# Optimization experiments

Measured on AMD Instinct MI355X. Metric: run time of the kernel, lower is better.

The kernel has to match this reference:

```python
import math
import jax, jax.numpy as jnp
from jax import lax
import numpy as np

D_MODEL = 1024
BATCH = 2
SEQ = 8192
DEPTH = 2
DEC_BATCH = 128
DEC_SEQ = 4
PAST_LEN = 2048
PAGE_SIZE = 128

MIX_W = D_MODEL
ML_W = MIX_W // 2
ML_HEADS = 4
ML_HD = ML_W // ML_HEADS
ML_CHUNK = 64
NSA_W = MIX_W - ML_W
NSA_HEADS = 8
NSA_HD = NSA_W // NSA_HEADS
KV_HEADS = 2
Q_PER_KV = NSA_HEADS // KV_HEADS
KV_W = KV_HEADS * NSA_HD
CMP_BLOCK = 32
CMP_STRIDE = 16
CMP_HIDDEN = 256
SEL_BLOCK = 64
N_SELECT = 16
WINDOW = 512
Q_BLOCK = 128
NUM_BUCKETS = 32
REL_MAX_DIST = 128
D_FF = 4 * D_MODEL
ALPHA = (2 * DEPTH) ** 0.25
BETA = (8 * DEPTH) ** -0.25
LN_EPS = 1e-5
NEG = -1e30
FORCE = 1e9
IN_SIZES = (ML_W, ML_W, ML_W, ML_W, ML_HEADS, ML_HEADS, NSA_W, KV_W, KV_W, KV_W, KV_W, KV_W, KV_W, 3 * NSA_HEADS)
N_IN = sum(IN_SIZES)


def layer_norm(x, g, b):
    xf = x.astype(jnp.float32)
    mu = xf.mean(-1, keepdims=True)
    var = jnp.square(xf - mu).mean(-1, keepdims=True)
    return ((xf - mu) * lax.rsqrt(var + LN_EPS) * g + b).astype(x.dtype)


def head_norm(h, g):
    mu = h.mean(-1, keepdims=True)
    var = jnp.square(h - mu).mean(-1, keepdims=True)
    return (h - mu) * lax.rsqrt(var + LN_EPS) * g.reshape(ML_HEADS, ML_HD).astype(jnp.float32)


def rel_bucket(dist):
    n = jnp.maximum(dist, 0)
    max_exact = NUM_BUCKETS // 2
    nf = jnp.maximum(n, 1).astype(jnp.float32)
    large = max_exact + (jnp.log(nf / max_exact) / math.log(REL_MAX_DIST / max_exact)
                         * (NUM_BUCKETS - max_exact)).astype(jnp.int32)
    large = jnp.minimum(large, NUM_BUCKETS - 1)
    return jnp.where(n < max_exact, n, large)


def masked_softmax(s, mask):
    return jax.nn.softmax(jnp.where(mask, s, NEG), axis=-1) * mask


def mlstm_chunk(carry, inputs):
    C, n, m0 = carry
    q, k, v, ig, lf = inputs
    T = q.shape[1]
    F = jnp.cumsum(lf, axis=1)
    m = F + jnp.maximum(m0[:, None], lax.cummax(ig - F, axis=1))
    causal = (jnp.arange(T)[:, None] >= jnp.arange(T)[None, :])[None, :, :, None]
    log_d = F[:, :, None] - F[:, None, :] + ig[:, None, :] - m[:, :, None]
    dmat = jnp.exp(jnp.where(causal, log_d, NEG))
    w = jnp.einsum('bthd,bshd->btsh', q, k) * dmat
    decay = jnp.exp(F + m0[:, None] - m)
    num = jnp.einsum('btsh,bshd->bthd', w, v) + jnp.einsum('bthk,bhkv->bthv', q, C) * decay[..., None]
    den = w.sum(axis=2) + jnp.einsum('bthk,bhk->bth', q, n) * decay
    h = num / jnp.maximum(jnp.abs(den), jnp.exp(-m))[..., None]
    m_end = m[:, -1]
    f_end = F[:, -1]
    w_end = jnp.exp(f_end[:, None] - F + ig - m_end[:, None])
    carry_decay = jnp.exp(f_end + m0 - m_end)
    C_new = carry_decay[..., None, None] * C + jnp.einsum('bth,bthk,bthv->bhkv', w_end, k, v)
    n_new = carry_decay[..., None] * n + jnp.einsum('bth,bthk->bhk', w_end, k)
    return (C_new, n_new, m_end), h


def mlstm_prompt(q, k, v, ig, lf):
    B, S = q.shape[0], q.shape[1]
    nc = S // ML_CHUNK
    chunks = tuple(a.reshape(B, nc, ML_CHUNK, *a.shape[2:]).swapaxes(0, 1) for a in (q, k, v, ig, lf))
    carry0 = (jnp.zeros((B, ML_HEADS, ML_HD, ML_HD), jnp.float32),
              jnp.zeros((B, ML_HEADS, ML_HD), jnp.float32),
              jnp.zeros((B, ML_HEADS), jnp.float32))
    carry, h = lax.scan(mlstm_chunk, carry0, chunks)
    return h.swapaxes(0, 1).reshape(B, S, ML_HEADS, ML_HD), carry


def mlstm_sample(q, k, v, ig, lf, C, n, m):
    carry = (C.astype(jnp.float32), n.astype(jnp.float32), m.astype(jnp.float32))
    carry, h = mlstm_chunk(carry, (q, k, v, ig, lf))
    return h, carry


def compress_kv(kv, pe, w1, w2):
    L = kv.shape[1]
    n_cmp = (L - CMP_BLOCK) // CMP_STRIDE + 1
    idx = (jnp.arange(n_cmp) * CMP_STRIDE)[:, None] + jnp.arange(CMP_BLOCK)[None, :]
    blocks = kv[:, idx] + pe.transpose(1, 0, 2)[:, :, None, :]
    w1r = w1.reshape(2, CMP_BLOCK, NSA_HD, CMP_HIDDEN)
    hid = jax.nn.gelu(jnp.einsum('bncsgd,scdh->bnsgh', blocks, w1r))
    return jnp.einsum('bnsgh,shd->bnsgd', hid, w2)


def nsa_attend(q, qpos, kc, vc, ks, vs, kw, vw, wpos, gates, rel_bias):
    B, T = q.shape[0], q.shape[1]
    scale = NSA_HD ** -0.5
    tbl = rel_bias.reshape(NUM_BUCKETS, KV_HEADS, Q_PER_KV)
    n_cmp = kc.shape[1]
    c_start = jnp.arange(n_cmp) * CMP_STRIDE
    dist_c = qpos[:, None] - (c_start + CMP_BLOCK - 1)[None, :]
    bias_c = tbl[rel_bucket(dist_c)].transpose(0, 2, 3, 1)[None]
    s_c = jnp.einsum('btgrd,bngd->btgrn', q, kc).astype(jnp.float32) * scale + bias_c
    p_c = masked_softmax(s_c, (dist_c >= 0)[None, :, None, None, :])
    o_c = jnp.einsum('btgrn,bngd->btgrd', p_c.astype(vc.dtype), vc)
    n_sel = ks.shape[1] // SEL_BLOCK
    s_start = jnp.arange(n_sel) * SEL_BLOCK
    cover = ((c_start[:, None] < s_start[None, :] + SEL_BLOCK)
             & (c_start[:, None] + CMP_BLOCK > s_start[None, :])).astype(jnp.float32)
    imp = jnp.einsum('btgrn,nj->btgj', p_c, cover)
    cur = qpos // SEL_BLOCK
    jb = jnp.arange(n_sel)
    forced = (jb[None] == 0) | (jb[None] == cur[:, None]) | (jb[None] == cur[:, None] - 1)
    future = s_start[None, :] > qpos[:, None]
    score = jnp.where(forced[None, :, None, :], FORCE, jnp.where(future[None, :, None, :], -FORCE, imp))
    n_top = min(N_SELECT, n_sel)
    _, top = lax.top_k(score, n_top)
    pos = (top[..., None] * SEL_BLOCK + jnp.arange(SEL_BLOCK)).reshape(B, T, KV_HEADS, n_top * SEL_BLOCK)
    bi = jnp.arange(B)[:, None, None, None]
    gi = jnp.arange(KV_HEADS)[None, None, :, None]
    k_sel = ks[bi, pos, gi]
    v_sel = vs[bi, pos, gi]
    dist_s = qpos[None, :, None, None] - pos
    bias_s = tbl.transpose(1, 0, 2)[gi, rel_bucket(dist_s)]
    s_s = jnp.einsum('btgrd,btgkd->btgrk', q, k_sel).astype(jnp.float32) * scale + jnp.swapaxes(bias_s, -1, -2)
    p_s = masked_softmax(s_s, (dist_s >= 0)[:, :, :, None, :])
    o_s = jnp.einsum('btgrk,btgkd->btgrd', p_s.astype(v_sel.dtype), v_sel)
    dist_w = qpos[:, None] - wpos[None, :]
    valid_w = ((dist_w >= 0) & (dist_w < WINDOW) & (wpos[None, :] >= 0))[None, :, None, None, :]
    bias_w = tbl[rel_bucket(dist_w)].transpose(0, 2, 3, 1)[None]
    s_w = jnp.einsum('btgrd,bwgd->btgrw', q, kw).astype(jnp.float32) * scale + bias_w
    p_w = masked_softmax(s_w, valid_w)
    o_w = jnp.einsum('btgrw,bwgd->btgrd', p_w.astype(vw.dtype), vw)
    return gates[..., 0:1] * o_c + gates[..., 1:2] * o_s + gates[..., 2:3] * o_w


def nsa_prompt(q, kv_c, kv_s, kv_w, gates, pe, w1, w2, rel_bias):
    B, S = q.shape[0], q.shape[1]
    ckv = compress_kv(kv_c, pe, w1, w2)
    kwp = jnp.pad(kv_w, ((0, 0), (WINDOW, 0), (0, 0), (0, 0), (0, 0)))

    def query_block(blk):
        t0 = blk * Q_BLOCK
        qpos = t0 + jnp.arange(Q_BLOCK)
        kw = lax.dynamic_slice_in_dim(kwp, t0, WINDOW + Q_BLOCK, axis=1)
        wpos = t0 - WINDOW + jnp.arange(WINDOW + Q_BLOCK)
        return nsa_attend(lax.dynamic_slice_in_dim(q, t0, Q_BLOCK, axis=1), qpos,
                          ckv[:, :, 0], ckv[:, :, 1], kv_s[:, :, 0], kv_s[:, :, 1],
                          kw[:, :, 0], kw[:, :, 1], wpos,
                          lax.dynamic_slice_in_dim(gates, t0, Q_BLOCK, axis=1), rel_bias)

    o = lax.map(query_block, jnp.arange(S // Q_BLOCK))
    o = jnp.moveaxis(o, 0, 1).reshape(B, S, KV_HEADS, Q_PER_KV, NSA_HD)
    win = min(WINDOW, S)
    return o, (kv_c, kv_s, kv_w[:, S - win:])


def gather_pages(pool, page_table):
    rows = pool[page_table]
    return rows.reshape(page_table.shape[0], page_table.shape[1] * PAGE_SIZE, *pool.shape[2:])


def nsa_sample(q, kv_c, kv_s, kv_w, gates, pool_c, pool_s, win_buf, page_table, pe, w1, w2, rel_bias):
    T = q.shape[1]
    past = page_table.shape[1] * PAGE_SIZE
    full_c = jnp.concatenate([gather_pages(pool_c, page_table), kv_c], axis=1)
    ckv = compress_kv(full_c, pe, w1, w2)
    full_s = jnp.concatenate([gather_pages(pool_s, page_table), kv_s], axis=1)
    pad = -full_s.shape[1] % SEL_BLOCK
    full_s = jnp.pad(full_s, ((0, 0), (0, pad), (0, 0), (0, 0), (0, 0)))
    kw_all = jnp.concatenate([win_buf, kv_w], axis=1)
    wb = win_buf.shape[1]
    wpos = past - wb + jnp.arange(wb + T)
    qpos = past + jnp.arange(T)
    o = nsa_attend(q, qpos, ckv[:, :, 0], ckv[:, :, 1], full_s[:, :, 0], full_s[:, :, 1],
                   kw_all[:, :, 0], kw_all[:, :, 1], wpos, gates, rel_bias)
    return o, (kv_c, kv_s, kw_all[:, -wb:])


def trunk_layer(x, c, w_ada, b_ada, w_in, b_gate, ml_norm_g, w_out, ln_g, ln_b, w_up, w_down, mlstm_fn, nsa_fn):
    B, T = x.shape[0], x.shape[1]
    f32 = jnp.float32
    sh1, sc1, g1, sh2, sc2, g2 = jnp.split((jax.nn.silu(c) @ w_ada + b_ada)[:, None, :], 6, axis=-1)
    u = x * (1 + sc1) + sh1
    split_idx = np.cumsum(IN_SIZES)[:-1].tolist()
    mq, mk, mv, mo, mi, mf, nq, ck, cv, sk, sv, wk, wv, ng = jnp.split(u @ w_in, split_idx, axis=-1)
    heads = (B, T, ML_HEADS, ML_HD)
    q = mq.reshape(heads).astype(f32)
    k = mk.reshape(heads).astype(f32) * ML_HD ** -0.5
    v = mv.reshape(heads).astype(f32)
    ig = (mi + b_gate[:ML_HEADS]).astype(f32)
    lf = jax.nn.log_sigmoid((mf + b_gate[ML_HEADS:]).astype(f32))
    h_ml, ml_state = mlstm_fn(q, k, v, ig, lf)

    def kv_pair(a, b):
        return jnp.stack([a.reshape(B, T, KV_HEADS, NSA_HD), b.reshape(B, T, KV_HEADS, NSA_HD)], axis=2)

    nsa_q = nq.reshape(B, T, KV_HEADS, Q_PER_KV, NSA_HD)
    gates = jax.nn.sigmoid(ng).reshape(B, T, KV_HEADS, Q_PER_KV, 3)
    o_nsa, nsa_state = nsa_fn(nsa_q, kv_pair(ck, cv), kv_pair(sk, sv), kv_pair(wk, wv), gates)
    h_ml = (head_norm(h_ml, ml_norm_g) * jax.nn.sigmoid(mo.reshape(heads).astype(f32))).reshape(B, T, ML_W)
# ... rest of the reference not shown
```

## Files before the change

kernel.hip:

```cpp
#include <hip/hip_runtime.h>
#include <cstdio>
#include <cstdint>
namespace pg8 {
#define PG8_LAS __attribute__((address_space(3)))
typedef unsigned short bf16_t;
typedef short bf16x8 __attribute__((ext_vector_type(8)));
typedef float f32x4 __attribute__((ext_vector_type(4)));
typedef unsigned u32x4 __attribute__((ext_vector_type(4)));
constexpr int BM = 256, BK = 64, HALF = 128, HTB = HALF * BK * 2  , STAGE_BYTES = 8 * HTB, NXCD = 8, WGM = 8;

__host__ __device__ __forceinline__ int lds_byte(int r, int c) { const int st = (r >> 4) * 2 + (c >> 5), rr = r & 15, cc = c & 31, ob = rr * 64 + cc * 2; return st * 1024 + (ob ^ (((ob >> 9) & 1) << 5)); }
__host__ __device__ __forceinline__ void stage_rc(int b, int& R, int& C) { const int st = b / 1024, sb = b % 1024, swz = sb ^ (((sb >> 9) & 1) << 5); R = (st >> 1) * 16 + swz / 64; C = (st & 1) * 32 + (swz % 64) / 2; }
__host__ __device__ __forceinline__ int perm32(int rho) { const int n = rho >> 4, i = rho & 15; return 8 * (i >> 2) + 4 * n + (i & 3); }

struct Unit { int pm, pn; };
struct Gemm { const bf16_t* A; const bf16_t* Bt; int K, lda, ldb; };

struct StaticOrder {
    int nM, nN, nwg, G, c;
    __host__ __device__ void init(int M, int N, int G_, int c_) { nM = M / BM; nN = N / BM; nwg = nM * nN; G = G_; c = c_; }
    __host__ __device__ bool next(int i, Unit& u) const {
        const long L = (long)i * G + c; if (L >= nwg) return false;
        int wgid = (int)L; { const int q = nwg / NXCD, r = nwg % NXCD, xcd = wgid % NXCD, off = wgid / NXCD; wgid = (xcd < r ? xcd * (q + 1) : r * (q + 1) + (xcd - r) * q) + off; }
        const int nig = WGM * nN, gid = wgid / nig, fm = gid * WGM, gsz = (nM - fm) < WGM ? (nM - fm) : WGM;
// ... 540 lines not shown
        const float* src = A.cache_cmp + (((size_t)l * NPHYS + phys) * PAGE + half * 64) * 256 + 4 * lane;
        const int cc = 4 * lane, s = cc >> 7, g = (cc >> 6) & 1, d = cc & 63;
        bf16* dst = (bf16*)(ws + WS_XC) + ((size_t)((l * 2 + s) * 2 + g) * XCP + MP + seq * PAST + pg * PAGE + half * 64) * 64 + d;
#pragma unroll 8
        for (int sl = 0; sl < 64; ++sl) { const f32x4 v = *(const f32x4*)(src + (size_t)sl * 256); v2u w; w.x = pk2(v[0], v[1]); w.y = pk2(v[2], v[3]); *(v2u*)(dst + (size_t)sl * 64) = w; }
    }
    for (int it = gw; it < DEPTH * DB * 8; it += NGW) {
        const int ch = it & 7, ls = it >> 3;
        const float* src = A.cache_win + ((size_t)ls * 512 + 4 + ch * 64) * 256 + 4 * lane;
        float* dst = A.out + O_WINS + ((size_t)ls * 512 + ch * 64) * 256 + 4 * lane;
        const int n = ch == 7 ? 60 : 64;
        for (int i = 0; i < n; ++i) *(f32x4*)(dst + (size_t)i * 256) = *(const f32x4*)(src + (size_t)i * 256);
    }
    for (int it = gw; it < 8; it += NGW) {
        float* BT = (float*)(ws + WS_BT) + it * 132;
        for (int dd = lane; dd < 129; dd += 64) BT[dd] = A.rel_bias[rel_bucket_dev(dd) * 8 + it] * 1.4426950408889634f;
    }
    for (int it = gw; it < DEPTH * 2 * 4 * 16; it += NGW) {
        const int kp = it & 15, hq = (it >> 4) & 3, ls = it >> 6, h = hq * 64 + lane;
        const float* pe = A.cmp_pe + (size_t)ls * 2048 + kp * 128; const float* w1 = A.cmp_w1 + ((size_t)ls * 2048 + kp * 128) * 256 + h;
        float acc = 0.f;
#pragma unroll 16
        for (int k = 0; k < 128; ++k) acc += pe[k] * w1[(size_t)k * 256];
        ((float*)(ws + WS_B1))[2048 + (ls * 16 + kp) * 256 + h] = acc;
    }
    for (int it = gw; it < DEPTH * 2 * 64; it += NGW) {
        const int d = it & 63, ls = it >> 6;
        for (int h = lane; h < 256; h += 64) ((bf16*)(ws + WS_W2T))[((size_t)ls * 64 + d) * 256 + h] = (bf16)f2bf(A.cmp_w2[((size_t)ls * 256 + h) * 64 + d]);
    }
}

__device__ __forceinline__ void phase_ada(CArgs& A, LAS unsigned char* lds, int tid) {
    for (int i = blockIdx.x * NTHR + tid; i < DEPTH * 2 * 256; i += gridDim.x * NTHR) { const float* p = (const float*)(A.ws + WS_B1) + 2048 + (i >> 8) * 16 * 256 + (i & 255);
        float acc = 0.f;
#pragma unroll
        for (int kp = 0; kp < 16; ++kp) acc += p[kp * 256];
        ((float*)(A.ws + WS_B1))[i] = acc; }
    LAS float* a = (LAS float*)lds;
    for (int task = blockIdx.x; task < DEPTH * 12 * 10; task += gridDim.x) {
        const int rb = task % 10, cb = (task / 10) % 12, l = task / 120;
        __syncthreads();
        for (int i = tid; i < 13 * 1024; i += NTHR) { const int row = rb * 13 + i / 1024, k = i & 1023;
            const float c = row < BATCH ? A.c_prompt[row * D + k] : A.c_sample[(row - BATCH) * D + k]; a[i] = c / (1.f + __expf(-c)); }
        __syncthreads();
        const int j = cb * 512 + tid;
        const float* w = A.w_ada + (size_t)l * D * 6144 + j;
        float acc[13];
#pragma unroll
        for (int r = 0; r < 13; ++r) acc[r] = 0.f;
        for (int k = 0; k < D; k += 4) { const float w0 = w[(size_t)k * 6144], w1 = w[(size_t)(k + 1) * 6144], w2 = w[(size_t)(k + 2) * 6144], w3 = w[(size_t)(k + 3) * 6144];
#pragma unroll
            for (int r = 0; r < 13; ++r) { const f32x4 a4 = *(const LAS f32x4*)(a + r * 1024 + k); acc[r] += (a4[0] * w0 + a4[1] * w1) + (a4[2] * w2 + a4[3] * w3); } }
// ... 466 lines not shown
    }
}
struct BrSel {
    const bf16* K; const bf16* V; size_t pitch; unsigned long long u0, u1, my0, my1; int cur, qpos, fq; const LAS float* bt; float farb;
    __device__ __forceinline__ bool pop(int& j) { if (u0) { j = __builtin_ctzll(u0); u0 &= u0 - 1ull; return true; } if (u1) { j = 64 + __builtin_ctzll(u1); u1 &= u1 - 1ull; return true; } return false; }
    __device__ __forceinline__ bool first(int& j) { return pop(j); }
    __device__ __forceinline__ bool next(int& j) { return pop(j); }
    __device__ __forceinline__ const bf16* kp(int j) const { return K + (size_t)j * 64 * 64; }
    __device__ __forceinline__ const bf16* vp(int j) const { return V + (size_t)j * 64; }
    __device__ __forceinline__ void mask(f32x4 (&st)[4], int j) const {
        const bool mine = j < 64 ? ((my0 >> j) & 1ull) != 0ull : ((my1 >> (j - 64)) & 1ull) != 0ull;
        if (j >= cur - 2) {
#pragma unroll
            for (int t = 0; t < 4; ++t)
#pragma unroll
                for (int i = 0; i < 4; ++i) { const int dist = qpos - (64 * j + 16 * t + 4 * fq + i); st[t][i] = (mine && dist >= 0) ? st[t][i] + bt[dist > 128 ? 128 : dist] : -INFINITY; }
        } else {
#pragma unroll
            for (int t = 0; t < 4; ++t)
#pragma unroll
                for (int i = 0; i < 4; ++i) st[t][i] = mine ? st[t][i] + farb : -INFINITY;
        }
    }
};
struct BrWin {
    const bf16* K; const bf16* V; size_t pitch; int jb, cur, qpos, fq; const LAS float* bt;
    __device__ __forceinline__ bool first(int& j) { j = jb; return jb <= cur; }
    __device__ __forceinline__ bool next(int& j) { ++jb; j = jb; return jb <= cur; }
    __device__ __forceinline__ const bf16* kp(int j) const { return K + (long)j * 64 * 64; }
    __device__ __forceinline__ const bf16* vp(int j) const { return V + (long)j * 64; }
    __device__ __forceinline__ void mask(f32x4 (&st)[4], int j) const {
#pragma unroll
        for (int t = 0; t < 4; ++t)
#pragma unroll
            for (int i = 0; i < 4; ++i) { const int dist = qpos - (64 * j + 16 * t + 4 * fq + i); st[t][i] = (dist >= 0 && dist < 512) ? st[t][i] + bt[dist > 128 ? 128 : dist] : -INFINITY; }
    }
};

__device__ __forceinline__ void nsa_tile(CArgs& A, int l, bool smp, int bs, int g, int tq, LAS float* wl, const LAS float* BT, int lane) {
    asm volatile("" : "+v"(lane));
    const int fr = lane & 15, fq = lane >> 4, tl = fr >> 2, rr = fr & 3;
    const int qpos0 = smp ? PAST : 4 * tq, row0 = smp ? MP + bs * DS : bs * SEQ + qpos0;
    const int qpos = qpos0 + tl, cur = qpos0 >> 6, h = g * 4 + rr;
    const size_t sbase = smp ? (size_t)MP + bs * 2112 : (size_t)bs * SEQ;
    const long wbase = smp ? (long)MP + bs * 528 - (PAST - 512) : (long)bs * SEQ;
    const size_t cbase = smp ? (size_t)1024 + bs * 128 : (size_t)bs * 512;
    const bf16* KS = (const bf16*)(A.ws + WS_KS) + l * KS_L + (size_t)g * TOTS * 64; const bf16* VTS = (const bf16*)(A.ws + WS_VTS) + l * KS_L + (size_t)g * 64 * TOTS;
    const bf16* KW = (const bf16*)(A.ws + WS_KW) + l * KW_L + (size_t)g * TOTWP * 64; const bf16* VTW = (const bf16*)(A.ws + WS_VTW) + l * KW_L + (size_t)g * 64 * TOTWP;
    const bf16* KC = (const bf16*)(A.ws + WS_KC) + l * KC_L + (size_t)g * NCB * 64 + cbase * 64; const bf16* VCT = (const bf16*)(A.ws + WS_VCT) + l * KC_L + (size_t)g * 64 * NCB + cbase;
    const LAS float* bt = BT + h * 132;
// ... 11 lines not shown
    for (int i = lane; i < 1088; i += 64) wl[i] = 0.f;
    LDS_WAIT();

    {
        const int ncv_max = qpos0 + 3 >= 31 ? ((qpos0 + 3 - 31) >> 4) + 1 : 0, nb64 = (ncv_max + 63) >> 6;
        float m = -1.0e30f, ls = 0.f;
        {
            for (int ib = 0; ib < nb64; ++ib) {
                KV cur; k_load(cur, KC + (size_t)ib * 64 * 64, fr, fq);
                f32x4 st[4]; qk_frag(cur, q, st);
                float bm = -INFINITY;
#pragma unroll
                for (int t = 0; t < 4; ++t)
#pragma unroll
                    for (int i = 0; i < 4; ++i) { const int n = 64 * ib + 16 * t + 4 * fq + i; const int dist = qpos - 16 * n - 31;
                        const float s = dist >= 0 ? st[t][i] + bt[dist > 128 ? 128 : dist] : -INFINITY; st[t][i] = s; bm = fmaxf(bm, s); }
                bm = xfq_max(bm);
                const float mn = fmaxf(m, bm); ls *= __builtin_amdgcn_exp2f(m - mn); m = mn;
#pragma unroll
                for (int t = 0; t < 4; ++t)
#pragma unroll
                    for (int i = 0; i < 4; ++i) ls += __builtin_amdgcn_exp2f(st[t][i] - mn);
            }
        }
        ls = xfq_sum(ls);
        const float inv = ls > 0.f ? 1.f / ls : 0.f;
        f32x4 o[4];
#pragma unroll
        for (int dt = 0; dt < 4; ++dt) o[dt] = (f32x4){0.f, 0.f, 0.f, 0.f};
        {
            for (int ib = 0; ib < nb64; ++ib) {
                KV cur; k_load(cur, KC + (size_t)ib * 64 * 64, fr, fq); v_load(cur, VCT + ib * 64, NCB, fr, fq);
                f32x4 st[4]; qk_frag(cur, q, st);
#pragma unroll
                for (int t = 0; t < 4; ++t) {
#pragma unroll
                    for (int i = 0; i < 4; ++i) { const int n = 64 * ib + 16 * t + 4 * fq + i; const int dist = qpos - 16 * n - 31;
                        st[t][i] = dist >= 0 ? __builtin_amdgcn_exp2f(st[t][i] + bt[dist > 128 ? 128 : dist] - m) * inv : 0.f; }
                    const float s4 = quad_sum((st[t][0] + st[t][1]) + (st[t][2] + st[t][3])), s3 = quad_sum(st[t][3]);
                    const int j0 = 16 * ib + 4 * t + fq;
                    if (rr == 0) { impA[tl * 136 + j0] = s4; impB[tl * 136 + j0 + 1] = s3; }
                }
                pv_frag(cur, st, o);
            }
        }
#pragma unroll
        for (int dt = 0; dt < 4; ++dt) out[dt] = out[dt] + o[dt] * gc;
    }
    LDS_WAIT();
    unsigned long long s0[4], s1[4];
#pragma unroll
    for (int t = 0; t < 4; ++t) topk_sel(impA[t * 136 + lane] + impB[t * 136 + lane], impA[t * 136 + 64 + lane] + impB[t * 136 + 64 + lane], cur, lane, s0[t], s1[t]);
    {
// ... 259 lines not shown
        if (i3 < n) { if (HASK) stage_commit(nxt + BLK, k1, tid); if (HASV) stage_commit(nxt + 3 * BLK, v1, tid); }
        __syncthreads();
    }
}
struct AdLin {
    const bf16* K; const bf16* V; unsigned vpitch;
    __device__ __forceinline__ v4u k(int i, int tid) const { return stage_issue(K + (size_t)i * 64 * 64, 64, tid); }
    __device__ __forceinline__ v4u v(int i, int tid) const { return stage_issue(V + (size_t)i * 64, vpitch, tid); }
};
struct AdList {
    const bf16* K; const bf16* V; unsigned vpitch; const LAS int* jl;
    __device__ __forceinline__ v4u k(int i, int tid) const { const int j = __builtin_amdgcn_readfirstlane(jl[i]); return stage_issue(K + (size_t)j * 64 * 64, 64, tid); }
    __device__ __forceinline__ v4u v(int i, int tid) const { const int j = __builtin_amdgcn_readfirstlane(jl[i]); return stage_issue(V + (size_t)j * 64, vpitch, tid); }
};
struct TileCtx { int fr, fq, qposA, qposB, qpos0, cur; const LAS float* bt; float farb; };
struct BodyCmpStat2 {
    const bf16x8 (&qa)[2]; const bf16x8 (&qb)[2]; const TileCtx& c; float (&ml)[2]; float (&lsl)[2];
    __device__ __forceinline__ void operator()(int ib, const LAS bf16* kb, const LAS bf16*) {
#pragma unroll
        for (int u = 0; u < 2; ++u) {
            f32x4 st[4]; qk_lds(kb, u ? qb : qa, c.fr, c.fq, st);
            const int qpos = u ? c.qposB : c.qposA;
            float bm = -INFINITY;
#pragma unroll
            for (int t = 0; t < 4; ++t)
#pragma unroll
                for (int i = 0; i < 4; ++i) { const int n = 64 * ib + 16 * t + 4 * c.fq + i; const int dist = qpos - 16 * n - 31; const int di = dist < 0 ? 0 : (dist > 128 ? 128 : dist);
                    const float bb = c.bt[di]; const float sc = dist >= 0 ? st[t][i] + bb : -INFINITY; st[t][i] = sc; bm = fmaxf(bm, sc); }
            const float mn = fmaxf(ml[u], bm); lsl[u] *= __builtin_amdgcn_exp2f(ml[u] - mn); ml[u] = mn;
#pragma unroll
            for (int t = 0; t < 4; ++t)
#pragma unroll
                for (int i = 0; i < 4; ++i) lsl[u] += __builtin_amdgcn_exp2f(st[t][i] - mn);
        }
    }
};
struct BodyCmpProb2 {
    const bf16x8 (&qa)[2]; const bf16x8 (&qb)[2]; const TileCtx& c; f32x4 (&oa)[4]; f32x4 (&ob)[4]; float m0, m1, inv0, inv1; LAS float* imp; int tl, rr;
    __device__ __forceinline__ void operator()(int ib, const LAS bf16* kb, const LAS bf16* vb) {
#pragma unroll
        for (int u = 0; u < 2; ++u) {
            f32x4 st[4]; qk_lds(kb, u ? qb : qa, c.fr, c.fq, st);
            const int qpos = u ? c.qposB : c.qposA; const float m = u ? m1 : m0, inv = u ? inv1 : inv0;
#pragma unroll
            for (int t = 0; t < 4; ++t) {
#pragma unroll
                for (int i = 0; i < 4; ++i) { const int n = 64 * ib + 16 * t + 4 * c.fq + i; const int dist = qpos - 16 * n - 31; const int di = dist < 0 ? 0 : (dist > 128 ? 128 : dist);
                    const float bb = c.bt[di]; st[t][i] = dist >= 0 ? __builtin_amdgcn_exp2f(st[t][i] + bb - m) * inv : 0.f; }
                const float s4 = quad_sum((st[t][0] + st[t][1]) + (st[t][2] + st[t][3])), s3 = quad_sum(st[t][3]);
                const int j0 = 16 * ib + 4 * t + c.fq;
                if (rr == 0) { LAS float* ip = imp + (4 * u + tl) * 136 + j0;
                    __hip_atomic_fetch_add(ip, s4, __ATOMIC_RELAXED, __HIP_MEMORY_SCOPE_WORKGROUP); __hip_atomic_fetch_add(ip + 1, s3, __ATOMIC_RELAXED, __HIP_MEMORY_SCOPE_WORKGROUP); }
            }
            if (u) pv_lds(vb, c.fr, c.fq, st, ob); else pv_lds(vb, c.fr, c.fq, st, oa);
        }
    }
};
struct BodySel2 {
    const bf16x8 (&qa)[2]; const bf16x8 (&qb)[2]; const TileCtx& c; f32x4 (&oa)[4]; f32x4 (&ob)[4]; float (&m)[2]; float (&ls)[2]; const LAS int* jl;
    unsigned long long wu0a, wu1a, wu0b, wu1b, my0a, my1a, my0b, my1b;
    __device__ __forceinline__ void operator()(int i, const LAS bf16* kb, const LAS bf16* vb) {
        const int j = __builtin_amdgcn_readfirstlane(jl[i]);
#pragma unroll
        for (int u = 0; u < 2; ++u) {
            const unsigned long long w0 = u ? wu0b : wu0a, w1 = u ? wu1b : wu1a;
            const bool tile_has = j < 64 ? ((w0 >> j) & 1ull) != 0ull : ((w1 >> (j - 64)) & 1ull) != 0ull;
            if (!tile_has) continue;
            const unsigned long long y0 = u ? my0b : my0a, y1 = u ? my1b : my1a;
            const bool mine = j < 64 ? ((y0 >> j) & 1ull) != 0ull : ((y1 >> (j - 64)) & 1ull) != 0ull;
            const int qpos = u ? c.qposB : c.qposA;
            f32x4 st[4]; qk_lds(kb, u ? qb : qa, c.fr, c.fq, st);
            float cc = mine ? c.farb : -INFINITY;
            if (j >= c.cur - 2) {
                cc = mine ? 0.f : -INFINITY;
#pragma unroll
                for (int t = 0; t < 4; ++t)
#pragma unroll
                    for (int e = 0; e < 4; ++e) { const int dist = qpos - (64 * j + 16 * t + 4 * c.fq + e); const int di = dist < 0 ? 0 : (dist > 128 ? 128 : dist);
                        const float bb = c.bt[di]; st[t][e] = dist >= 0 ? st[t][e] + bb : -INFINITY; }
            }
            if (u) softmax_pv_lds(vb, c.fr, c.fq, st, cc, ob, m[1], ls[1]); else softmax_pv_lds(vb, c.fr, c.fq, st, cc, oa, m[0], ls[0]);
        }
    }
};
struct BodyWin2 {
    const bf16x8 (&qa)[2]; const bf16x8 (&qb)[2]; const TileCtx& c; f32x4 (&oa)[4]; f32x4 (&ob)[4]; float (&m)[2]; float (&ls)[2]; int j0;
    __device__ __forceinline__ void operator()(int i, const LAS bf16* kb, const LAS bf16* vb) {
        const int j = j0 + i;
#pragma unroll
        for (int u = 0; u < 2; ++u) {
            const int qpos = u ? c.qposB : c.qposA, qp0 = c.qpos0 + 4 * u;
            if (qp0 + 3 - 64 * j < 0 || qp0 - (64 * j + 63) >= 512) continue;
            f32x4 st[4]; qk_lds(kb, u ? qb : qa, c.fr, c.fq, st);
            float cc = c.farb;
            const bool interior = (qp0 + 3 - 64 * j < 512) && (qp0 - (64 * j + 63) >= 128);
            if (!interior) {
                cc = 0.f;
#pragma unroll
                for (int t = 0; t < 4; ++t)
#pragma unroll
                    for (int e = 0; e < 4; ++e) { const int dist = qpos - (64 * j + 16 * t + 4 * c.fq + e); const int di = dist < 0 ? 0 : (dist > 128 ? 128 : dist);
                        const float bb = c.bt[di]; st[t][e] = (dist >= 0 && dist < 512) ? st[t][e] + bb : -INFINITY; }
            }
            if (u) softmax_pv_lds(vb, c.fr, c.fq, st, cc, ob, m[1], ls[1]); else softmax_pv_lds(vb, c.fr, c.fq, st, cc, oa, m[0], ls[0]);
        }
    }
};

__device__ __forceinline__ void nsa_group(CArgs& A, int l, int b, int g, int tg, LAS unsigned char* lds, int tid) {
    asm volatile("" : "+v"(tid));
    const int lane = tid & 63, wave = tid >> 6, fr = lane & 15, fq = lane >> 4, tl = fr >> 2, rr = fr & 3;
    LAS bf16* sbuf = (LAS bf16*)(lds + NG_KB);
    LAS float* imp = (LAS float*)(lds + NG_IMP) + wave * 1088; const LAS float* BT = (const LAS float*)(lds + NG_BT);
    LAS unsigned long long* msk = (LAS unsigned long long*)(lds + NG_MSK);
    LAS int* jl = (LAS int*)(lds + NG_JL);
    const int qpos0 = 64 * tg + 8 * wave, cur = tg, row0 = b * SEQ + qpos0, h = g * 4 + rr;
    const LAS float* bt = BT + h * 132;
    const TileCtx cx{fr, fq, qpos0 + tl, qpos0 + 4 + tl, qpos0, cur, bt, bt[128]};
    bf16x8 qa[2], qb[2];
    {   const bf16* qp = (const bf16*)(A.ws + WS_NQ) + (size_t)(row0 + tl) * 512 + g * 256 + rr * 64 + 8 * fq;
// ... 31 lines not shown
    gu0 = __builtin_amdgcn_readfirstlane((unsigned)gu0) | ((unsigned long long)__builtin_amdgcn_readfirstlane((unsigned)(gu0 >> 32)) << 32);
    gu1 = __builtin_amdgcn_readfirstlane((unsigned)gu1) | ((unsigned long long)__builtin_amdgcn_readfirstlane((unsigned)(gu1 >> 32)) << 32);
    const int nsel0 = __popcll(gu0), nsel = nsel0 + __popcll(gu1);
    if (wave == 0) {
        const unsigned long long below = (1ull << lane) - 1ull;
        if ((gu0 >> lane) & 1ull) jl[__popcll(gu0 & below)] = lane;
        if ((gu1 >> lane) & 1ull) jl[nsel0 + __popcll(gu1 & below)] = 64 + lane;
    }
    __syncthreads();
    const float* gt = (const float*)(A.ws + WS_GATE) + (size_t)(row0 + tl) * 32 + 8 + h * 3;
    {
        float m[2] = {-1.0e30f, -1.0e30f}, ls[2] = {0.f, 0.f}; f32x4 oa[4], ob[4];
#pragma unroll
        for (int dt = 0; dt < 4; ++dt) { oa[dt] = (f32x4){0.f, 0.f, 0.f, 0.f}; ob[dt] = (f32x4){0.f, 0.f, 0.f, 0.f}; }
        const AdList ad{(const bf16*)(A.ws + WS_KS) + l * KS_L + (size_t)g * TOTS * 64 + (size_t)b * SEQ * 64, (const bf16*)(A.ws + WS_VTS) + l * KS_L + (size_t)g * 64 * TOTS + (size_t)b * SEQ, (unsigned)TOTS, jl};
        { BodySel2 bd{qa, qb, cx, oa, ob, m, ls, jl, wu0a, wu1a, wu0b, wu1b, my0a, my1a, my0b, my1b}; staged_sweep2<true, true>(nsel, ad, bd, sbuf, tid); }
        const float la = xfq_sum(ls[0]), lb = xfq_sum(ls[1]);
        const float wa = la > 0.f ? sigmoidf_(gt[1]) / la : 0.f, wb = lb > 0.f ? sigmoidf_(gt[4 * 32 + 1]) / lb : 0.f;
#pragma unroll
        for (int dt = 0; dt < 4; ++dt) { outa[dt] = outa[dt] + oa[dt] * wa; outb[dt] = outb[dt] + ob[dt] * wb; }
    }
    {
        float m[2] = {-1.0e30f, -1.0e30f}, ls[2] = {0.f, 0.f}; f32x4 oa[4], ob[4];
#pragma unroll
        for (int dt = 0; dt < 4; ++dt) { oa[dt] = (f32x4){0.f, 0.f, 0.f, 0.f}; ob[dt] = (f32x4){0.f, 0.f, 0.f, 0.f}; }
        int j0 = (64 * tg - 511) >> 6; if (j0 < 0) j0 = 0;
        const AdLin ad{(const bf16*)(A.ws + WS_KW) + l * KW_L + (size_t)g * TOTWP * 64 + ((size_t)b * SEQ + (size_t)j0 * 64) * 64, (const bf16*)(A.ws + WS_VTW) + l * KW_L + (size_t)g * 64 * TOTWP + (size_t)b * SEQ + (size_t)j0 * 64, (unsigned)TOTWP};
        { BodyWin2 bd{qa, qb, cx, oa, ob, m, ls, j0}; staged_sweep2<true, true>(cur - j0 + 1, ad, bd, sbuf, tid); }
        const float la = xfq_sum(ls[0]), lb = xfq_sum(ls[1]);
        const float wa = la > 0.f ? sigmoidf_(gt[2]) / la : 0.f, wb = lb > 0.f ? sigmoidf_(gt[4 * 32 + 2]) / lb : 0.f;
#pragma unroll
// ... 19 lines not shown
            __syncthreads();
            if (tid == 0) tw[0] = (int)__hip_atomic_fetch_add(qh + qsel * 64, 1u, __ATOMIC_RELAXED, __HIP_MEMORY_SCOPE_AGENT);
            __syncthreads();
            const int t = tw[0];
            if (t >= qlen) break;
            if (qsel < 4) nsa_group(A, l, qsel >> 1, qsel & 1, 127 - t, lds, tid);
            else { const int tt = t * NWAVES + wave; nsa_tile(A, l, true, tt >> 1, tt & 1, 0, (LAS float*)(lds + NG_IMP) + wave * 1088, btl, lane); }
        }
    }
}

constexpr int PH_PER_LAYER = 9, PH_L0 = 3, N_PHASES = PH_L0 + DEPTH * PH_PER_LAYER;
#ifndef REP_MASK
#define REP_MASK 0
#endif
#define REPS(b) for (int rep_ = 0; rep_ < (((REP_MASK) >> (b)) & 1) + 1; ++rep_)
#ifndef MK_PER_PHASE
#define MK_PER_PHASE 0
#endif

__device__ __forceinline__ int fresh_tid() { int t = threadIdx.x; asm volatile("" : "+v"(t)); return t; }
__device__ __forceinline__ CArgs* kargs() { unsigned long long p = (unsigned long long)__builtin_amdgcn_kernarg_segment_ptr(); asm volatile("" : "+s"(p)); return (CArgs*)p; }
#define A (*kargs())
#define IN(k) (lo <= (k) && (k) < hi)
#define SEAM(k) do { if (IN(k) && IN((k) + 1)) xcd_barrier(bar); } while (0)
template <int l>
__device__ __forceinline__ void layer_phases(LAS unsigned char* lds, const XcdBarrier& bar, int G, int NGW, int lo, int hi) {
    unsigned char* ws = A.ws;
    float* const ADA = (float*)(ws + WS_ADA);
    float* const X = (float*)(ws + WS_X);
    float* const Z = (float*)(ws + WS_Z);
// ... 95 lines not shown
    extern __shared__ __attribute__((aligned(16))) unsigned char lds_raw[];
    LAS unsigned char* lds = (LAS unsigned char*)lds_raw;
    const int G = gridDim.x, NGW = G * NWAVES;
    unsigned char* ws = A.ws;
    for (int u = threadIdx.x; u < (LDS_BYTES - LDSCTL_OFF) / 4; u += NTHR) ((LAS unsigned*)(lds + LDSCTL_OFF))[u] = 0u;
    __syncthreads();
    XcdBarrier bar; bar.bar = (unsigned*)(ws + WS_CTL) + CW_BAR; bar.x = 0; bar.st = nullptr;
    if (!MK_PER_PHASE) bar = xcd_barrier_post((unsigned*)(ws + WS_CTL) + CW_BAR, (volatile LAS unsigned*)(lds + MISC_OFF) + 8);
    const int lo = A.ph_lo, hi = A.ph_hi;

    float* const ADA = (float*)(ws + WS_ADA);
    float* const X = (float*)(ws + WS_X);
    float* const Z = (float*)(ws + WS_Z);
    bf16* const U = (bf16*)(ws + WS_U);

    if (IN(0)) { const int tid = fresh_tid(), lane = tid & 63, wave = __builtin_amdgcn_readfirstlane(tid >> 6), gw = blockIdx.x * NWAVES + wave; (void)tid; REPS(0) { phase_p0a(A, lds, gw, NGW, lane, wave); prep_cache_images(A, lds, gw, NGW, lane, wave); } }
    SEAM(0);
    if (IN(1)) { const int tid = fresh_tid(); REPS(7) { phase_ada(A, lds, tid); } }
    SEAM(1);
    if (IN(2)) {
        const int tid = fresh_tid(), lane = tid & 63, wave = __builtin_amdgcn_readfirstlane(tid >> 6), gw = blockIdx.x * NWAVES + wave;
        for (int r = gw; r < M; r += NGW) {
            const float* ad = ADA + (size_t)cond_of_row(r) * 6144;
            mod_row(r < MP ? A.x_prompt + (size_t)r * D : A.x_sample + (size_t)(r - MP) * D, ad, ad + 1024, U + (size_t)r * D, lane);
        }
    }
    SEAM(2);

    layer_phases<0>(lds, bar, G, NGW, lo, hi);
    layer_phases<1>(lds, bar, G, NGW, lo, hi);
    static_assert(DEPTH == 2, "two layers");
#undef IN
#undef SEAM
#undef A
}

// ... 30 lines not shown
```

Baseline: 3.555 ms.

## Merge ada and cache-prep phases, pair two query tiles per K/V fragment load

Moves the adaLN projection into phase 0 alongside cache-image prep, removing one grid-wide barrier, and defers the B1 reduction to phase 2. Attention tile bodies now load K and V fragments once from LDS and run MFMAs for both query sub-tiles, instead of reloading per sub-tile. Masking uses a sentinel -inf bias entry at index 129 instead of branches, and a fast path applies a constant far bias for fully distant compressed blocks. Selected-branch skipping is now per wave (union of both masks), so some tiles may be computed needlessly, and holding both sub-tiles' state together raises register pressure.

```diff
diff --git a/kernel.hip b/kernel.hip
--- a/kernel.hip
+++ b/kernel.hip
@@ -578,7 +578,7 @@
     }
     for (int it = gw; it < 8; it += NGW) {
         float* BT = (float*)(ws + WS_BT) + it * 132;
-        for (int dd = lane; dd < 129; dd += 64) BT[dd] = A.rel_bias[rel_bucket_dev(dd) * 8 + it] * 1.4426950408889634f;
+        for (int dd = lane; dd < 132; dd += 64) BT[dd] = dd <= 128 ? A.rel_bias[rel_bucket_dev(dd) * 8 + it] * 1.4426950408889634f : -INFINITY;
     }
     for (int it = gw; it < DEPTH * 2 * 4 * 16; it += NGW) {
         const int kp = it & 15, hq = (it >> 4) & 3, ls = it >> 6, h = hq * 64 + lane;
@@ -594,12 +594,14 @@
     }
 }
 
-__device__ __forceinline__ void phase_ada(CArgs& A, LAS unsigned char* lds, int tid) {
+__device__ __forceinline__ void b1_reduce(CArgs& A, int tid) {
     for (int i = blockIdx.x * NTHR + tid; i < DEPTH * 2 * 256; i += gridDim.x * NTHR) { const float* p = (const float*)(A.ws + WS_B1) + 2048 + (i >> 8) * 16 * 256 + (i & 255);
         float acc = 0.f;
 #pragma unroll
         for (int kp = 0; kp < 16; ++kp) acc += p[kp * 256];
         ((float*)(A.ws + WS_B1))[i] = acc; }
+}
+__device__ __forceinline__ void phase_ada(CArgs& A, LAS unsigned char* lds, int tid) {
     LAS float* a = (LAS float*)lds;
     for (int task = blockIdx.x; task < DEPTH * 12 * 10; task += gridDim.x) {
         const int rb = task % 10, cb = (task / 10) % 12, l = task / 120;
@@ -1096,7 +1098,7 @@
 #pragma unroll
             for (int t = 0; t < 4; ++t)
 #pragma unroll
-                for (int i = 0; i < 4; ++i) { const int dist = qpos - (64 * j + 16 * t + 4 * fq + i); st[t][i] = (mine && dist >= 0) ? st[t][i] + bt[dist > 128 ? 128 : dist] : -INFINITY; }
+                for (int i = 0; i < 4; ++i) { const int dist = qpos - (64 * j + 16 * t + 4 * fq + i); st[t][i] = st[t][i] + bt[(!mine || dist < 0) ? 129 : (dist > 128 ? 128 : dist)]; }
         } else {
 #pragma unroll
             for (int t = 0; t < 4; ++t)
@@ -1115,7 +1117,7 @@
 #pragma unroll
         for (int t = 0; t < 4; ++t)
 #pragma unroll
-            for (int i = 0; i < 4; ++i) { const int dist = qpos - (64 * j + 16 * t + 4 * fq + i); st[t][i] = (dist >= 0 && dist < 512) ? st[t][i] + bt[dist > 128 ? 128 : dist] : -INFINITY; }
+            for (int i = 0; i < 4; ++i) { const int dist = qpos - (64 * j + 16 * t + 4 * fq + i); st[t][i] = st[t][i] + bt[(unsigned)dist >= 512u ? 129 : (dist > 128 ? 128 : dist)]; }
     }
 };
 
@@ -1157,7 +1159,7 @@
                 for (int t = 0; t < 4; ++t)
 #pragma unroll
                     for (int i = 0; i < 4; ++i) { const int n = 64 * ib + 16 * t + 4 * fq + i; const int dist = qpos - 16 * n - 31;
-                        const float s = dist >= 0 ? st[t][i] + bt[dist > 128 ? 128 : dist] : -INFINITY; st[t][i] = s; bm = fmaxf(bm, s); }
+                        const float s = st[t][i] + bt[dist < 0 ? 129 : (dist > 128 ? 128 : dist)]; st[t][i] = s; bm = fmaxf(bm, s); }
                 bm = xfq_max(bm);
                 const float mn = fmaxf(m, bm); ls *= __builtin_amdgcn_exp2f(m - mn); m = mn;
 #pragma unroll
@@ -1179,7 +1181,7 @@
                 for (int t = 0; t < 4; ++t) {
 #pragma unroll
                     for (int i = 0; i < 4; ++i) { const int n = 64 * ib + 16 * t + 4 * fq + i; const int dist = qpos - 16 * n - 31;
-                        st[t][i] = dist >= 0 ? __builtin_amdgcn_exp2f(st[t][i] + bt[dist > 128 ? 128 : dist] - m) * inv : 0.f; }
+                        st[t][i] = __builtin_amdgcn_exp2f(st[t][i] + bt[dist < 0 ? 129 : (dist > 128 ? 128 : dist)] - m) * inv; }
                     const float s4 = quad_sum((st[t][0] + st[t][1]) + (st[t][2] + st[t][3])), s3 = quad_sum(st[t][3]);
                     const int j0 = 16 * ib + 4 * t + fq;
                     if (rr == 0) { impA[tl * 136 + j0] = s4; impB[tl * 136 + j0 + 1] = s3; }
@@ -1469,96 +1471,150 @@
     __device__ __forceinline__ v4u v(int i, int tid) const { const int j = __builtin_amdgcn_readfirstlane(jl[i]); return stage_issue(V + (size_t)j * 64, vpitch, tid); }
 };
 struct TileCtx { int fr, fq, qposA, qposB, qpos0, cur; const LAS float* bt; float farb; };
+struct KF { bf16x8 k[8]; };
+struct VF { v4u v[8]; };
+__device__ __forceinline__ void kf_load(KF& f, const LAS bf16* kb, int fr, int fq) {
+#pragma unroll
+    for (int t = 0; t < 4; ++t) { const LAS bf16* p = kb + (16 * t + fr) * SKP + 8 * fq; f.k[2 * t] = *(const LAS bf16x8*)p; f.k[2 * t + 1] = *(const LAS bf16x8*)(p + 32); }
+}
+__device__ __forceinline__ void vf_load(VF& f, const LAS bf16* vb, int fr, int fq) {
+#pragma unroll
+    for (int h = 0; h < 2; ++h)
+#pragma unroll
+        for (int dt = 0; dt < 4; ++dt) { const LAS bf16* p = vb + (16 * dt + fr) * SKP + 32 * h + 4 * fq;
+            const v2u a = *(const LAS v2u*)p, b = *(const LAS v2u*)(p + 16); v4u w; w.x = a.x; w.y = a.y; w.z = b.x; w.w = b.y; f.v[4 * h + dt] = w; }
+}
+__device__ __forceinline__ void qk2(const KF& f, const bf16x8 (&qa)[2], const bf16x8 (&qb)[2], f32x4 (&sa)[4], f32x4 (&sb)[4]) {
+#pragma unroll
+    for (int t = 0; t < 4; ++t) { const f32x4 z = {0.f, 0.f, 0.f, 0.f};
+        sa[t] = MFMA16(f.k[2 * t + 1], qa[1], MFMA16(f.k[2 * t], qa[0], z)); sb[t] = MFMA16(f.k[2 * t + 1], qb[1], MFMA16(f.k[2 * t], qb[0], z)); }
+}
+__device__ __forceinline__ void pv2(const VF& f, const f32x4 (&sa)[4], const f32x4 (&sb)[4], f32x4 (&oa)[4], f32x4 (&ob)[4]) {
+#pragma unroll
+    for (int h = 0; h < 2; ++h) {
+        v4u pa, pb;
+        pa.x = pk2(sa[2 * h][0], sa[2 * h][1]); pa.y = pk2(sa[2 * h][2], sa[2 * h][3]); pa.z = pk2(sa[2 * h + 1][0], sa[2 * h + 1][1]); pa.w = pk2(sa[2 * h + 1][2], sa[2 * h + 1][3]);
+        pb.x = pk2(sb[2 * h][0], sb[2 * h][1]); pb.y = pk2(sb[2 * h][2], sb[2 * h][3]); pb.z = pk2(sb[2 * h + 1][0], sb[2 * h + 1][1]); pb.w = pk2(sb[2 * h + 1][2], sb[2 * h + 1][3]);
+        const bf16x8 fa = __builtin_bit_cast(bf16x8, pa), fb = __builtin_bit_cast(bf16x8, pb);
+#pragma unroll
+        for (int dt = 0; dt < 4; ++dt) { const bf16x8 vv = __builtin_bit_cast(bf16x8, f.v[4 * h + dt]); oa[dt] = MFMA16(vv, fa, oa[dt]); ob[dt] = MFMA16(vv, fb, ob[dt]); }
+    }
+}
+__device__ __forceinline__ float max16(const f32x4 (&st)[4]) {
+    float bm = fmaxf(fmaxf(st[0][0], st[0][1]), fmaxf(st[0][2], st[0][3]));
+#pragma unroll
+    for (int t = 1; t < 4; ++t) bm = fmaxf(bm, fmaxf(fmaxf(st[t][0], st[t][1]), fmaxf(st[t][2], st[t][3])));
+    return bm;
+}
+__device__ __forceinline__ void softmax_pv2(const LAS bf16* vb, int fr, int fq, f32x4 (&sa)[4], f32x4 (&sb)[4], float ca, float cb, f32x4 (&oa)[4], f32x4 (&ob)[4], float (&m)[2], float (&ls)[2]) {
+    float ba = max16(sa) + ca, bb = max16(sb) + cb;
+    ba = fmaxf(ba, __shfl_xor(ba, 16)); bb = fmaxf(bb, __shfl_xor(bb, 16)); ba = fmaxf(ba, __shfl_xor(ba, 32)); bb = fmaxf(bb, __shfl_xor(bb, 32));
+    const float ma = fmaxf(m[0], ba), mb = fmaxf(m[1], bb), xa = __builtin_amdgcn_exp2f(m[0] - ma), xb = __builtin_amdgcn_exp2f(m[1] - mb);
+    m[0] = ma; m[1] = mb; ls[0] *= xa; ls[1] *= xb;
+#pragma unroll
+    for (int dt = 0; dt < 4; ++dt) { oa[dt] = oa[dt] * xa; ob[dt] = ob[dt] * xb; }
+    const float da = ca - ma, db = cb - mb;
+#pragma unroll
+    for (int t = 0; t < 4; ++t)
+#pragma unroll
+        for (int i = 0; i < 4; ++i) { const float pa = __builtin_amdgcn_exp2f(sa[t][i] + da), pb = __builtin_amdgcn_exp2f(sb[t][i] + db); sa[t][i] = pa; sb[t][i] = pb; ls[0] += pa; ls[1] += pb; }
+    VF vf; vf_load(vf, vb, fr, fq);
+    pv2(vf, sa, sb, oa, ob);
+}
 struct BodyCmpStat2 {
     const bf16x8 (&qa)[2]; const bf16x8 (&qb)[2]; const TileCtx& c; float (&ml)[2]; float (&lsl)[2];
     __device__ __forceinline__ void operator()(int ib, const LAS bf16* kb, const LAS bf16*) {
-#pragma unroll
-        for (int u = 0; u < 2; ++u) {
-            f32x4 st[4]; qk_lds(kb, u ? qb : qa, c.fr, c.fq, st);
-            const int qpos = u ? c.qposB : c.qposA;
-            float bm = -INFINITY;
+        KF kf; kf_load(kf, kb, c.fr, c.fq);
+        f32x4 sa[4], sb[4]; qk2(kf, qa, qb, sa, sb);
+        if (c.qpos0 - 16 * (64 * ib + 63) - 31 >= 128) {
+#pragma unroll
+            for (int t = 0; t < 4; ++t) { sa[t] = sa[t] + c.farb; sb[t] = sb[t] + c.farb; }
+        } else {
 #pragma unroll
             for (int t = 0; t < 4; ++t)
 #pragma unroll
-                for (int i = 0; i < 4; ++i) { const int n = 64 * ib + 16 * t + 4 * c.fq + i; const int dist = qpos - 16 * n - 31; const int di = dist < 0 ? 0 : (dist > 128 ? 128 : dist);
-                    const float bb = c.bt[di]; const float sc = dist >= 0 ? st[t][i] + bb : -INFINITY; st[t][i] = sc; bm = fmaxf(bm, sc); }
-            const float mn = fmaxf(ml[u], bm); lsl[u] *= __builtin_amdgcn_exp2f(ml[u] - mn); ml[u] = mn;
-#pragma unroll
-            for (int t = 0; t < 4; ++t)
-#pragma unroll
-                for (int i = 0; i < 4; ++i) lsl[u] += __builtin_amdgcn_exp2f(st[t][i] - mn);
-        }
+                for (int i = 0; i < 4; ++i) { const int n = 64 * ib + 16 * t + 4 * c.fq + i; const int da = c.qposA - 16 * n - 31, db = c.qposB - 16 * n - 31;
+                    sa[t][i] += c.bt[da < 0 ? 129 : (da > 128 ? 128 : da)]; sb[t][i] += c.bt[db < 0 ? 129 : (db > 128 ? 128 : db)]; }
+        }
+        const float ma = fmaxf(ml[0], max16(sa)), mb = fmaxf(ml[1], max16(sb));
+        lsl[0] *= __builtin_amdgcn_exp2f(ml[0] - ma); lsl[1] *= __builtin_amdgcn_exp2f(ml[1] - mb); ml[0] = ma; ml[1] = mb;
+#pragma unroll
+        for (int t = 0; t < 4; ++t)
+#pragma unroll
+            for (int i = 0; i < 4; ++i) { lsl[0] += __builtin_amdgcn_exp2f(sa[t][i] - ma); lsl[1] += __builtin_amdgcn_exp2f(sb[t][i] - mb); }
     }
 };
 struct BodyCmpProb2 {
     const bf16x8 (&qa)[2]; const bf16x8 (&qb)[2]; const TileCtx& c; f32x4 (&oa)[4]; f32x4 (&ob)[4]; float m0, m1, inv0, inv1; LAS float* imp; int tl, rr;
     __device__ __forceinline__ void operator()(int ib, const LAS bf16* kb, const LAS bf16* vb) {
-#pragma unroll
-        for (int u = 0; u < 2; ++u) {
-            f32x4 st[4]; qk_lds(kb, u ? qb : qa, c.fr, c.fq, st);
-            const int qpos = u ? c.qposB : c.qposA; const float m = u ? m1 : m0, inv = u ? inv1 : inv0;
-#pragma unroll
-            for (int t = 0; t < 4; ++t) {
-#pragma unroll
-                for (int i = 0; i < 4; ++i) { const int n = 64 * ib + 16 * t + 4 * c.fq + i; const int dist = qpos - 16 * n - 31; const int di = dist < 0 ? 0 : (dist > 128 ? 128 : dist);
-                    const float bb = c.bt[di]; st[t][i] = dist >= 0 ? __builtin_amdgcn_exp2f(st[t][i] + bb - m) * inv : 0.f; }
-                const float s4 = quad_sum((st[t][0] + st[t][1]) + (st[t][2] + st[t][3])), s3 = quad_sum(st[t][3]);
-                const int j0 = 16 * ib + 4 * t + c.fq;
-                if (rr == 0) { LAS float* ip = imp + (4 * u + tl) * 136 + j0;
-                    __hip_atomic_fetch_add(ip, s4, __ATOMIC_RELAXED, __HIP_MEMORY_SCOPE_WORKGROUP); __hip_atomic_fetch_add(ip + 1, s3, __ATOMIC_RELAXED, __HIP_MEMORY_SCOPE_WORKGROUP); }
-            }
-            if (u) pv_lds(vb, c.fr, c.fq, st, ob); else pv_lds(vb, c.fr, c.fq, st, oa);
-        }
+        KF kf; kf_load(kf, kb, c.fr, c.fq);
+        f32x4 sa[4], sb[4]; qk2(kf, qa, qb, sa, sb);
+        if (c.qpos0 - 16 * (64 * ib + 63) - 31 >= 128) {
+            const float da = c.farb - m0, db = c.farb - m1;
+#pragma unroll
+            for (int t = 0; t < 4; ++t)
+#pragma unroll
+                for (int i = 0; i < 4; ++i) { sa[t][i] = __builtin_amdgcn_exp2f(sa[t][i] + da) * inv0; sb[t][i] = __builtin_amdgcn_exp2f(sb[t][i] + db) * inv1; }
+        } else {
+#pragma unroll
+            for (int t = 0; t < 4; ++t)
+#pragma unroll
+                for (int i = 0; i < 4; ++i) { const int n = 64 * ib + 16 * t + 4 * c.fq + i; const int da = c.qposA - 16 * n - 31, db = c.qposB - 16 * n - 31;
+                    sa[t][i] = __builtin_amdgcn_exp2f(sa[t][i] + c.bt[da < 0 ? 129 : (da > 128 ? 128 : da)] - m0) * inv0;
+                    sb[t][i] = __builtin_amdgcn_exp2f(sb[t][i] + c.bt[db < 0 ? 129 : (db > 128 ? 128 : db)] - m1) * inv1; }
+        }
+#pragma unroll
+        for (int t = 0; t < 4; ++t) {
+            const float a4 = quad_sum((sa[t][0] + sa[t][1]) + (sa[t][2] + sa[t][3])), a3 = quad_sum(sa[t][3]), b4 = quad_sum((sb[t][0] + sb[t][1]) + (sb[t][2] + sb[t][3])), b3 = quad_sum(sb[t][3]);
+            const int j0 = 16 * ib + 4 * t + c.fq;
+            if (rr == 0) { LAS float* ip = imp + tl * 136 + j0;
+                __hip_atomic_fetch_add(ip, a4, __ATOMIC_RELAXED, __HIP_MEMORY_SCOPE_WORKGROUP); __hip_atomic_fetch_add(ip + 1, a3, __ATOMIC_RELAXED, __HIP_MEMORY_SCOPE_WORKGROUP);
+                __hip_atomic_fetch_add(ip + 4 * 136, b4, __ATOMIC_RELAXED, __HIP_MEMORY_SCOPE_WORKGROUP); __hip_atomic_fetch_add(ip + 4 * 136 + 1, b3, __ATOMIC_RELAXED, __HIP_MEMORY_SCOPE_WORKGROUP); }
+        }
+        VF vf; vf_load(vf, vb, c.fr, c.fq);
+        pv2(vf, sa, sb, oa, ob);
     }
 };
 struct BodySel2 {
     const bf16x8 (&qa)[2]; const bf16x8 (&qb)[2]; const TileCtx& c; f32x4 (&oa)[4]; f32x4 (&ob)[4]; float (&m)[2]; float (&ls)[2]; const LAS int* jl;
-    unsigned long long wu0a, wu1a, wu0b, wu1b, my0a, my1a, my0b, my1b;
+    unsigned long long wu0, wu1, my0a, my1a, my0b, my1b;
     __device__ __forceinline__ void operator()(int i, const LAS bf16* kb, const LAS bf16* vb) {
         const int j = __builtin_amdgcn_readfirstlane(jl[i]);
-#pragma unroll
-        for (int u = 0; u < 2; ++u) {
-            const unsigned long long w0 = u ? wu0b : wu0a, w1 = u ? wu1b : wu1a;
-            const bool tile_has = j < 64 ? ((w0 >> j) & 1ull) != 0ull : ((w1 >> (j - 64)) & 1ull) != 0ull;
-            if (!tile_has) continue;
-            const unsigned long long y0 = u ? my0b : my0a, y1 = u ? my1b : my1a;
-            const bool mine = j < 64 ? ((y0 >> j) & 1ull) != 0ull : ((y1 >> (j - 64)) & 1ull) != 0ull;
-            const int qpos = u ? c.qposB : c.qposA;
-            f32x4 st[4]; qk_lds(kb, u ? qb : qa, c.fr, c.fq, st);
-            float cc = mine ? c.farb : -INFINITY;
-            if (j >= c.cur - 2) {
-                cc = mine ? 0.f : -INFINITY;
-#pragma unroll
-                for (int t = 0; t < 4; ++t)
-#pragma unroll
-                    for (int e = 0; e < 4; ++e) { const int dist = qpos - (64 * j + 16 * t + 4 * c.fq + e); const int di = dist < 0 ? 0 : (dist > 128 ? 128 : dist);
-                        const float bb = c.bt[di]; st[t][e] = dist >= 0 ? st[t][e] + bb : -INFINITY; }
-            }
-            if (u) softmax_pv_lds(vb, c.fr, c.fq, st, cc, ob, m[1], ls[1]); else softmax_pv_lds(vb, c.fr, c.fq, st, cc, oa, m[0], ls[0]);
-        }
+        const bool wave_has = j < 64 ? ((wu0 >> j) & 1ull) != 0ull : ((wu1 >> (j - 64)) & 1ull) != 0ull;
+        if (!wave_has) return;
+        const bool minea = j < 64 ? ((my0a >> j) & 1ull) != 0ull : ((my1a >> (j - 64)) & 1ull) != 0ull, mineb = j < 64 ? ((my0b >> j) & 1ull) != 0ull : ((my1b >> (j - 64)) & 1ull) != 0ull;
+        KF kf; kf_load(kf, kb, c.fr, c.fq);
+        f32x4 sa[4], sb[4]; qk2(kf, qa, qb, sa, sb);
+        float ca = minea ? c.farb : -INFINITY, cb = mineb ? c.farb : -INFINITY;
+        if (j >= c.cur - 2) {
+            ca = minea ? 0.f : -INFINITY; cb = mineb ? 0.f : -INFINITY;
+#pragma unroll
+            for (int t = 0; t < 4; ++t)
+#pragma unroll
+                for (int e = 0; e < 4; ++e) { const int key = 64 * j + 16 * t + 4 * c.fq + e; const int da = c.qposA - key, db = c.qposB - key;
+                    sa[t][e] += c.bt[da < 0 ? 129 : (da > 128 ? 128 : da)]; sb[t][e] += c.bt[db < 0 ? 129 : (db > 128 ? 128 : db)]; }
+        }
+        softmax_pv2(vb, c.fr, c.fq, sa, sb, ca, cb, oa, ob, m, ls);
     }
 };
 struct BodyWin2 {
     const bf16x8 (&qa)[2]; const bf16x8 (&qb)[2]; const TileCtx& c; f32x4 (&oa)[4]; f32x4 (&ob)[4]; float (&m)[2]; float (&ls)[2]; int j0;
     __device__ __forceinline__ void operator()(int i, const LAS bf16* kb, const LAS bf16* vb) {
         const int j = j0 + i;
-#pragma unroll
-        for (int u = 0; u < 2; ++u) {
-            const int qpos = u ? c.qposB : c.qposA, qp0 = c.qpos0 + 4 * u;
-            if (qp0 + 3 - 64 * j < 0 || qp0 - (64 * j + 63) >= 512) continue;
-            f32x4 st[4]; qk_lds(kb, u ? qb : qa, c.fr, c.fq, st);
-            float cc = c.farb;
-            const bool interior = (qp0 + 3 - 64 * j < 512) && (qp0 - (64 * j + 63) >= 128);
-            if (!interior) {
-                cc = 0.f;
-#pragma unroll
-                for (int t = 0; t < 4; ++t)
-#pragma unroll
-                    for (int e = 0; e < 4; ++e) { const int dist = qpos - (64 * j + 16 * t + 4 * c.fq + e); const int di = dist < 0 ? 0 : (dist > 128 ? 128 : dist);
-                        const float bb = c.bt[di]; st[t][e] = (dist >= 0 && dist < 512) ? st[t][e] + bb : -INFINITY; }
-            }
-            if (u) softmax_pv_lds(vb, c.fr, c.fq, st, cc, ob, m[1], ls[1]); else softmax_pv_lds(vb, c.fr, c.fq, st, cc, oa, m[0], ls[0]);
-        }
+        if (c.qpos0 + 7 - 64 * j < 0 || c.qpos0 - (64 * j + 63) >= 512) return;
+        KF kf; kf_load(kf, kb, c.fr, c.fq);
+        f32x4 sa[4], sb[4]; qk2(kf, qa, qb, sa, sb);
+        float ca = c.farb, cb = c.farb;
+        const bool interior = (c.qpos0 + 7 - 64 * j < 512) && (c.qpos0 - (64 * j + 63) >= 128);
+        if (!interior) {
+            ca = 0.f; cb = 0.f;
+#pragma unroll
+            for (int t = 0; t < 4; ++t)
+#pragma unroll
+                for (int e = 0; e < 4; ++e) { const int key = 64 * j + 16 * t + 4 * c.fq + e; const int da = c.qposA - key, db = c.qposB - key;
+                    sa[t][e] += c.bt[(unsigned)da >= 512u ? 129 : (da > 128 ? 128 : da)]; sb[t][e] += c.bt[(unsigned)db >= 512u ? 129 : (db > 128 ? 128 : db)]; }
+        }
+        softmax_pv2(vb, c.fr, c.fq, sa, sb, ca, cb, oa, ob, m, ls);
     }
 };
 
@@ -1620,7 +1676,7 @@
 #pragma unroll
         for (int dt = 0; dt < 4; ++dt) { oa[dt] = (f32x4){0.f, 0.f, 0.f, 0.f}; ob[dt] = (f32x4){0.f, 0.f, 0.f, 0.f}; }
         const AdList ad{(const bf16*)(A.ws + WS_KS) + l * KS_L + (size_t)g * TOTS * 64 + (size_t)b * SEQ * 64, (const bf16*)(A.ws + WS_VTS) + l * KS_L + (size_t)g * 64 * TOTS + (size_t)b * SEQ, (unsigned)TOTS, jl};
-        { BodySel2 bd{qa, qb, cx, oa, ob, m, ls, jl, wu0a, wu1a, wu0b, wu1b, my0a, my1a, my0b, my1b}; staged_sweep2<true, true>(nsel, ad, bd, sbuf, tid); }
+        { BodySel2 bd{qa, qb, cx, oa, ob, m, ls, jl, wu0a | wu0b, wu1a | wu1b, my0a, my1a, my0b, my1b}; staged_sweep2<true, true>(nsel, ad, bd, sbuf, tid); }
         const float la = xfq_sum(ls[0]), lb = xfq_sum(ls[1]);
         const float wa = la > 0.f ? sigmoidf_(gt[1]) / la : 0.f, wb = lb > 0.f ? sigmoidf_(gt[4 * 32 + 1]) / lb : 0.f;
 #pragma unroll
@@ -1670,7 +1726,12 @@
 #ifndef REP_MASK
 #define REP_MASK 0
 #endif
-#define REPS(b) for (int rep_ = 0; rep_ < (((REP_MASK) >> (b)) & 1) + 1; ++rep_)
+__device__ __forceinline__ int rep_count(int b) { int n = (((REP_MASK) >> b) & 1) + 1; asm volatile("" : "+s"(n)); return n; }
+#if REP_MASK
+#define REPS(b) _Pragma("unroll 1") for (int rep_ = 0, nrep_ = rep_count(b); rep_ < nrep_; ++rep_)
+#else
+#define REPS(b) for (int rep_ = 0; rep_ < 1; ++rep_)
+#endif
 #ifndef MK_PER_PHASE
 #define MK_PER_PHASE 0
 #endif
@@ -1796,12 +1857,13 @@
     float* const Z = (float*)(ws + WS_Z);
     bf16* const U = (bf16*)(ws + WS_U);
 
-    if (IN(0)) { const int tid = fresh_tid(), lane = tid & 63, wave = __builtin_amdgcn_readfirstlane(tid >> 6), gw = blockIdx.x * NWAVES + wave; (void)tid; REPS(0) { phase_p0a(A, lds, gw, NGW, lane, wave); prep_cache_images(A, lds, gw, NGW, lane, wave); } }
+    if (IN(0)) { const int tid = fresh_tid(), lane = tid & 63, wave = __builtin_amdgcn_readfirstlane(tid >> 6), gw = blockIdx.x * NWAVES + wave;
+        REPS(7) { phase_ada(A, lds, tid); } __syncthreads();
+        REPS(0) { phase_p0a(A, lds, gw, NGW, lane, wave); prep_cache_images(A, lds, gw, NGW, lane, wave); } }
     SEAM(0);
-    if (IN(1)) { const int tid = fresh_tid(); REPS(7) { phase_ada(A, lds, tid); } }
-    SEAM(1);
     if (IN(2)) {
         const int tid = fresh_tid(), lane = tid & 63, wave = __builtin_amdgcn_readfirstlane(tid >> 6), gw = blockIdx.x * NWAVES + wave;
+        b1_reduce(A, tid);
         for (int r = gw; r < M; r += NGW) {
             const float* ad = ADA + (size_t)cond_of_row(r) * 6144;
             mod_row(r < MP ? A.x_prompt + (size_t)r * D : A.x_sample + (size_t)(r - MP) * D, ad, ad + 1024, U + (size_t)r * D, lane);
```

New measurement: 3.386 ms. -4.7%, faster.
